# Kernel tuning notes

Hardware: AMD Instinct MI355X
Metric: run time of the kernel (lower is better)

## Reference

```python
"""Hybrid decoder layer with parallel head groups (Hymba-style integration).

One layer, causal at every position:
  h   = RMSNorm(x)
  P   = h @ W_in                         single combined projection, columns partitioned:
        [ pool channels (1024) | q (8x128) | k (8x128) | v (8x128) ]
  A   = multi-scale causal pooling mixer on the pool channels (4 groups, windows 2/4/8/16,
        trailing mean minus token, per-group linear map, per-channel scale)
  B   = dilated sliding-window attention, 8 heads, patterns (128,1),(512,4),(2048,16),
        keys gathered by stride, ALiBi penalty, branches merged by softmax denominators
  x   = x + concat(RMSNorm(A), RMSNorm(B)) @ W_out
  x   = x + relu(RMSNorm(x) @ W_up)^2 @ W_down
  out = RMSNorm(x)
Input x: (BATCH, SEQ, D_MODEL) float32. Output: (BATCH, SEQ, D_MODEL).
"""
import jax, jax.numpy as jnp
from jax import lax

D_MODEL = 2048
BATCH = 2
SEQ = 16384
DEPTH = 1

MIX_WIDTH = D_MODEL
POOL_WIDTH = MIX_WIDTH // 2
POOL_WINDOWS = (2, 4, 8, 16)
POOL_GROUP = POOL_WIDTH // len(POOL_WINDOWS)
ATTN_WIDTH = MIX_WIDTH - POOL_WIDTH
HEAD_DIM = 128
N_HEADS = ATTN_WIDTH // HEAD_DIM
DILATED_PATTERNS = ((128, 1), (512, 4), (2048, 16))
MAX_WINDOW = max(w for w, _ in DILATED_PATTERNS)
Q_BLOCK = 128
IN_WIDTH = POOL_WIDTH + 3 * ATTN_WIDTH
D_FF = 4 * D_MODEL
NORM_EPS = 1e-6


def rmsnorm(x, g):
    xf = x.astype(jnp.float32)
    y = xf * lax.rsqrt(jnp.mean(xf * xf, axis=-1, keepdims=True) + NORM_EPS)
    return (y * g.astype(jnp.float32)).astype(x.dtype)


def alibi_slopes():
    return 2.0 ** (-8.0 * jnp.arange(1, N_HEADS + 1, dtype=jnp.float32) / N_HEADS)


def pool_mixer(u, pool_w, pool_scale):
    B, S, _ = u.shape
    uf = u.astype(jnp.float32)
    cs = jnp.cumsum(uf, axis=1)
    pos = jnp.arange(1, S + 1, dtype=jnp.float32)[None, :, None]
    diffs = []
    for g, w in enumerate(POOL_WINDOWS):
        c = cs[..., g * POOL_GROUP:(g + 1) * POOL_GROUP]
        trailing = c - jnp.pad(c, ((0, 0), (w, 0), (0, 0)))[:, :S]
        mean = trailing / jnp.minimum(pos, float(w))
        diffs.append(mean - uf[..., g * POOL_GROUP:(g + 1) * POOL_GROUP])
    d = jnp.stack(diffs, axis=2).astype(u.dtype)
    y = jnp.einsum('bsgc,gcf->bsgf', d, pool_w).reshape(B, S, POOL_WIDTH)
    return y * pool_scale


def dilated_attention(q, k, v, slopes):
    B, S, H, Dh = q.shape
    scale = Dh ** -0.5
    kp = jnp.pad(k, ((0, 0), (MAX_WINDOW, 0), (0, 0), (0, 0)))
    vp = jnp.pad(v, ((0, 0), (MAX_WINDOW, 0), (0, 0), (0, 0)))
    qi = jnp.arange(Q_BLOCK)

    def block(b0):
        qb = lax.dynamic_slice_in_dim(q, b0, Q_BLOCK, axis=1).astype(jnp.float32) * scale
        kwin = lax.dynamic_slice_in_dim(kp, b0, Q_BLOCK + MAX_WINDOW, axis=1)
        vwin = lax.dynamic_slice_in_dim(vp, b0, Q_BLOCK + MAX_WINDOW, axis=1)
        ms, dens, nums = [], [], []
        for window, dil in DILATED_PATTERNS:
            dist = jnp.arange(window // dil + 1) * dil
            idx = qi[:, None] + MAX_WINDOW - dist[None, :]
            valid = (b0 + qi)[:, None] >= dist[None, :]
            kg = jnp.take(kwin, idx, axis=1).astype(jnp.float32)
            vg = jnp.take(vwin, idx, axis=1).astype(jnp.float32)
            s = jnp.einsum('bqhd,bqjhd->bqhj', qb, kg)
            s = s - slopes[:, None] * dist.astype(jnp.float32)[None, :]
            s = jnp.where(valid[None, :, None, :], s, -jnp.inf)
            m = jnp.max(s, axis=-1)
            p = jnp.exp(s - m[..., None])
            ms.append(m)
            dens.append(jnp.sum(p, axis=-1))
            nums.append(jnp.einsum('bqhj,bqjhd->bqhd', p, vg))
        m_all = jnp.stack(ms)
        w = jnp.exp(m_all - jnp.max(m_all, axis=0))
        den = jnp.sum(w * jnp.stack(dens), axis=0)
        num = jnp.sum(w[..., None] * jnp.stack(nums), axis=0)
        return num / den[..., None]

    starts = jnp.arange(S // Q_BLOCK) * Q_BLOCK
    out = lax.map(block, starts)
    return out.transpose(1, 0, 2, 3, 4).reshape(B, S, H * Dh).astype(q.dtype)


def setup_inputs(seed: int = 0) -> dict:
    key = jax.random.key(seed)
    ks = jax.random.split(key, 12)
    f32 = jnp.float32
    x = jax.random.normal(ks[0], (BATCH, SEQ, D_MODEL), f32)
    norm_mix_g = 1.0 + 0.05 * jax.random.normal(ks[1], (DEPTH, D_MODEL), f32)
    w_in = jax.random.normal(ks[2], (DEPTH, D_MODEL, IN_WIDTH), f32) * D_MODEL ** -0.5
    pool_w = jax.random.normal(ks[3], (DEPTH, len(POOL_WINDOWS), POOL_GROUP, POOL_GROUP), f32) * POOL_GROUP ** -0.5
    pool_scale = 1.0 + 0.1 * jax.random.normal(ks[4], (DEPTH, POOL_WIDTH), f32)
    pool_out_norm_g = 1.0 + 0.05 * jax.random.normal(ks[5], (DEPTH, POOL_WIDTH), f32)
    attn_out_norm_g = 1.0 + 0.05 * jax.random.normal(ks[6], (DEPTH, ATTN_WIDTH), f32)
    w_out = jax.random.normal(ks[7], (DEPTH, MIX_WIDTH, D_MODEL), f32) * MIX_WIDTH ** -0.5
    norm_mlp_g = 1.0 + 0.05 * jax.random.normal(ks[8], (DEPTH, D_MODEL), f32)
    w_up = jax.random.normal(ks[9], (DEPTH, D_MODEL, D_FF), f32) * D_MODEL ** -0.5
    w_down = jax.random.normal(ks[10], (DEPTH, D_FF, D_MODEL), f32) * D_FF ** -0.5
    norm_final_g = 1.0 + 0.05 * jax.random.normal(ks[11], (D_MODEL,), f32)
    return {"x": x, "norm_mix_g": norm_mix_g, "w_in": w_in, "pool_w": pool_w,
            "pool_scale": pool_scale, "pool_out_norm_g": pool_out_norm_g,
            "attn_out_norm_g": attn_out_norm_g, "w_out": w_out, "norm_mlp_g": norm_mlp_g,
            "w_up": w_up, "w_down": w_down, "norm_final_g": norm_final_g}


def reference(x, norm_mix_g, w_in, pool_w, pool_scale, pool_out_norm_g, attn_out_norm_g,
              w_out, norm_mlp_g, w_up, w_down, norm_final_g):
    B, S, _ = x.shape
    slopes = alibi_slopes()
    for l in range(DEPTH):
        h = rmsnorm(x, norm_mix_g[l])
        proj = h @ w_in[l]
        u = proj[..., :POOL_WIDTH]
        qkv = proj[..., POOL_WIDTH:].reshape(B, S, 3, N_HEADS, HEAD_DIM)
        y_pool = rmsnorm(pool_mixer(u, pool_w[l], pool_scale[l]), pool_out_norm_g[l])
        y_attn = rmsnorm(dilated_attention(qkv[:, :, 0], qkv[:, :, 1], qkv[:, :, 2], slopes),
                         attn_out_norm_g[l])
        x = x + jnp.concatenate([y_pool, y_attn], axis=-1) @ w_out[l]
        h = rmsnorm(x, norm_mlp_g[l])
        x = x + jnp.square(jax.nn.relu(h @ w_up[l])) @ w_down[l]
    return rmsnorm(x, norm_final_g)
```

## Files before the change

kernel.hip:

```cpp
#include <hip/hip_runtime.h>
#include <hip/hip_cooperative_groups.h>
#include <cstdio>
#include <cstdint>
#include <cmath>
namespace cg = cooperative_groups;
namespace pg8 {
#define PG8_LAS __attribute__((address_space(3)))
typedef unsigned short bf16_t;
typedef short bf16x8 __attribute__((ext_vector_type(8)));
typedef float f32x4 __attribute__((ext_vector_type(4)));
typedef unsigned u32x4 __attribute__((ext_vector_type(4)));
constexpr int BM = 256, BK = 64, HALF = 128, HTB = HALF * BK * 2  , STAGE_BYTES = 8 * HTB, NXCD = 8, WGM = 8;

__host__ __device__ __forceinline__ int lds_byte(int r, int c) { const int st = (r >> 4) * 2 + (c >> 5), rr = r & 15, cc = c & 31, ob = rr * 64 + cc * 2; return st * 1024 + (ob ^ (((ob >> 9) & 1) << 5)); }
__host__ __device__ __forceinline__ void stage_rc(int b, int& R, int& C) { const int st = b / 1024, sb = b % 1024, swz = sb ^ (((sb >> 9) & 1) << 5); R = (st >> 1) * 16 + swz / 64; C = (st & 1) * 32 + (swz % 64) / 2; }
__host__ __device__ __forceinline__ int perm32(int rho) { const int n = rho >> 4, i = rho & 15; return 8 * (i >> 2) + 4 * n + (i & 3); }

struct Unit { int pm, pn; };
struct Gemm { const bf16_t* A; const bf16_t* Bt; int M, N, K; };

struct StaticOrder {
    int nM, nN, nwg, G, c;
    __host__ __device__ void init(int M, int N, int G_, int c_) { nM = M / BM; nN = N / BM; nwg = nM * nN; G = G_; c = c_; }
    __host__ __device__ bool next(int i, Unit& u) const {
// ... 188 lines not shown
    const float* base; float* out; int ldc;
    __device__ __forceinline__ void operator()(const f32x4 (&acc)[2][2][4][2], const Unit& u, int wr, int wc, int fr, int fq) const {
        const int col0 = u.pn * BM + wc * 32 + 4 * fq;
#pragma unroll
        for (int ai = 0; ai < 2; ++ai)
#pragma unroll
            for (int m = 0; m < 4; ++m) { const int r = ai * HALF + wr * 64 + m * 16 + fr; const size_t off = (size_t)(u.pm * BM + r) * ldc + col0;
#pragma unroll
                for (int bj = 0; bj < 2; ++bj)
#pragma unroll
                    for (int n = 0; n < 2; ++n) { const f32x4 bs = *(const f32x4*)(base + off + bj * HALF + n * 16); *(f32x4*)(out + off + bj * HALF + n * 16) = bs + acc[ai][bj][m][n]; } }
    }
};
}

constexpr int BATCH = 2, SEQ = 16384, DM = 2048, M = BATCH * SEQ;
constexpr int POOLW = 1024, ATTW = 1024, NHEAD = 8, HD = 128, INW = 4096, DFF = 8192;
constexpr float EPS = 1e-6f;
constexpr float QSCALE = 0.08838834764831845f * 1.4426950408889634f;
constexpr float LOG2E = 1.4426950408889634f;
constexpr int NWAVES = 8, NTHREADS = 512;

constexpr size_t MiB = 1u << 20;
constexpr size_t WS_WCAT = 2 * MiB;
constexpr size_t WS_WOUT = 18 * MiB;
constexpr size_t WS_WUP = 26 * MiB;
constexpr size_t WS_WDN = 58 * MiB;
constexpr size_t WS_XN = 96 * MiB;
constexpr size_t WS_PROJ = 224 * MiB;
constexpr size_t WS_CAT = 480 * MiB;
constexpr size_t WS_OPART = 608 * MiB;
constexpr size_t WS_ML = 800 * MiB;
constexpr size_t WS_H = 224 * MiB;
constexpr size_t WS_END = 806 * MiB;

constexpr int RING_BYTES = 131072;
constexpr int LDS_BYTES = 147456;

#define LAS __attribute__((address_space(3)))
typedef unsigned short bf16;
typedef unsigned v4u __attribute__((ext_vector_type(4)));
typedef unsigned v2u __attribute__((ext_vector_type(2)));
typedef float f32x4 __attribute__((ext_vector_type(4)));
typedef float f32x2 __attribute__((ext_vector_type(2)));
typedef float f32x16 __attribute__((ext_vector_type(16)));
typedef short bf16x8 __attribute__((ext_vector_type(8)));
typedef short s16x4 __attribute__((ext_vector_type(4)));

__device__ __forceinline__ unsigned f2bf(float f) { unsigned u = __builtin_bit_cast(unsigned, f); return (u + 0x7fffu + ((u >> 16) & 1u)) >> 16; }
__device__ __forceinline__ unsigned pk2(float lo, float hi) { return f2bf(lo) | (f2bf(hi) << 16); }
__device__ __forceinline__ float bflo(unsigned w) { return __builtin_bit_cast(float, w << 16); }
__device__ __forceinline__ float bfhi(unsigned w) { return __builtin_bit_cast(float, w & 0xffff0000u); }
__device__ __forceinline__ float wave_sum(float v) {
#pragma unroll
    for (int o = 1; o < 64; o <<= 1) v += __shfl_xor(v, o);
    return v;
}

__device__ __forceinline__ void p0_transpose_item(const float* W, int ldw, int K, int N, bf16* WT, int row_off, int nscale, float sc, LAS float* scr, int item, int lane) {
    const int nblk = N / 32, kb = item / nblk, nb = item % nblk, k0 = 64 * kb, n0 = 32 * nb;
    const float s = (n0 < nscale) ? sc : 1.0f;
#pragma unroll 8
    for (int i = 0; i < 32; ++i) { const int kk = 2 * i + (lane >> 5); scr[kk * 33 + (lane & 31)] = W[(size_t)(k0 + kk) * ldw + n0 + (lane & 31)] * s; }
    asm volatile("s_waitcnt lgkmcnt(0)" ::: "memory");
    const int c = lane & 7;
#pragma unroll
    for (int j = 0; j < 4; ++j) { const int n = (lane >> 3) + 8 * j; const LAS float* sp = scr + (8 * c) * 33 + n;
        v4u o; o.x = pk2(sp[0 * 33], sp[1 * 33]); o.y = pk2(sp[2 * 33], sp[3 * 33]); o.z = pk2(sp[4 * 33], sp[5 * 33]); o.w = pk2(sp[6 * 33], sp[7 * 33]);
        *(v4u*)(WT + (size_t)(row_off + n0 + n) * K + k0 + 8 * c) = o; }
    asm volatile("s_waitcnt lgkmcnt(0)" ::: "memory");
}
template <bool BF> __device__ __forceinline__ void rms_row(const float* xrow, const float* g, void* orow, int lane) {
    const f32x4* xr = (const f32x4*)xrow + lane; const f32x4* gr = (const f32x4*)g + lane;
    f32x4 v[8]; float s = 0.f;
#pragma unroll
    for (int j = 0; j < 8; ++j) { v[j] = xr[64 * j]; s += (v[j].x * v[j].x + v[j].y * v[j].y) + (v[j].z * v[j].z + v[j].w * v[j].w); }
    const float rstd = 1.0f / sqrtf(wave_sum(s) * (1.0f / DM) + EPS);
#pragma unroll
    for (int j = 0; j < 8; ++j) { const f32x4 gg = gr[64 * j]; const f32x4 o = v[j] * rstd * gg;
        if (BF) { v2u w; w.x = pk2(o.x, o.y); w.y = pk2(o.z, o.w); ((v2u*)orow)[64 * j + lane] = w; }
        else ((f32x4*)orow)[64 * j + lane] = o; }
}

constexpr int VSTRIDE = 272;
constexpr int VTILE_BYTES = 32 * VSTRIDE;
__device__ __forceinline__ int crow(int r, int hi) { return (r & 3) + 8 * (r >> 2) + 4 * hi; }
__device__ __forceinline__ s16x4 vtr(const LAS char* p) { typedef short v4i16_t __attribute__((ext_vector_type(4))); return __builtin_bit_cast(s16x4, __builtin_amdgcn_ds_read_tr16_b64_v4i16((LAS v4i16_t*)p)); }

__device__ __forceinline__ void attn_wave_unit(const bf16* __restrict__ proj, bf16* __restrict__ opart, f32x2* __restrict__ ml, int wu, LAS char* vl, int lane) {
    const int p = wu >> 13, rem = wu & 8191, bh = rem >> 9, b = bh >> 3, h = bh & 7, blk = rem & 511;
    const int ls = 2 * p, r = blk >> (9 - ls), ib = blk & ((512 >> ls) - 1);
    const int q = lane & 31, hi = lane >> 5;
    const size_t rowbase = (size_t)b * SEQ + r;
    const size_t qrow = rowbase + ((size_t)(ib * 32 + q) << ls);
    bf16x8 qf[8];
    { const bf16* Qp = proj + qrow * INW + POOLW + h * HD + 8 * hi;
#pragma unroll
      for (int s = 0; s < 8; ++s) qf[s] = *(const bf16x8*)(Qp + 16 * s); }
    float m = -1e30f, l = 0.f;
    f32x16 o[4];
#pragma unroll
    for (int c = 0; c < 4; ++c)
#pragma unroll
        for (int e = 0; e < 16; ++e) o[c][e] = 0.f;
    const float sl = __builtin_amdgcn_exp2f(-(float)(h + 1)) * LOG2E * (float)(1 << ls);
    const LAS char* vrd = vl + (4 * hi + ((lane & 15) >> 2)) * VSTRIDE + (16 * ((lane >> 4) & 1) + 4 * (lane & 3)) * 2;
    LAS char* vwr = vl + (lane >> 4) * VSTRIDE + (lane & 15) * 16;
    const int kt0 = ib >= 4 ? 0 : 4 - ib;
    for (int kt = kt0; kt < 5; ++kt) {
        const int ik0 = ib * 32 - 128 + 32 * kt;
        bf16x8 kf[8];
        { const bf16* Kp = proj + (rowbase + ((size_t)(ik0 + q) << ls)) * INW + POOLW + ATTW + h * HD + 8 * hi;
#pragma unroll
          for (int s = 0; s < 8; ++s) kf[s] = *(const bf16x8*)(Kp + 16 * s); }
        v4u vv[8];
        { const bf16* Vp = proj + (rowbase + ((size_t)(ik0 + (lane >> 4)) << ls)) * INW + POOLW + 2 * ATTW + h * HD + (lane & 15) * 8;
#pragma unroll
          for (int j = 0; j < 8; ++j) vv[j] = *(const v4u*)(Vp + ((size_t)(4 * j) << ls) * INW); }
        f32x16 s;
#pragma unroll
        for (int e = 0; e < 16; ++e) s[e] = 0.f;
#pragma unroll
        for (int ss = 0; ss < 8; ++ss) s = __builtin_amdgcn_mfma_f32_32x32x16_bf16(kf[ss], qf[ss], s, 0, 0, 0);
        const int dbase = q + 128 - 32 * kt;
        float mx = -INFINITY;
#pragma unroll
        for (int e = 0; e < 16; ++e) { const int dl = dbase - crow(e, hi); float v = s[e] - sl * (float)dl; v = (dl < 0 || dl > 128) ? -INFINITY : v; s[e] = v; mx = fmaxf(mx, v); }
        mx = fmaxf(mx, __shfl_xor(mx, 32));
        const float mn = fmaxf(m, mx), alpha = __builtin_amdgcn_exp2f(m - mn);
        m = mn;
        float ps = 0.f;
#pragma unroll
        for (int e = 0; e < 16; ++e) { s[e] = __builtin_amdgcn_exp2f(s[e] - mn); ps += s[e]; }
        l = l * alpha + ps;
#pragma unroll
        for (int c = 0; c < 4; ++c)
#pragma unroll
            for (int e = 0; e < 16; ++e) o[c][e] *= alpha;
        v4u pw0, pw1;
        pw0.x = pk2(s[0], s[1]); pw0.y = pk2(s[2], s[3]); pw0.z = pk2(s[4], s[5]); pw0.w = pk2(s[6], s[7]);
        pw1.x = pk2(s[8], s[9]); pw1.y = pk2(s[10], s[11]); pw1.z = pk2(s[12], s[13]); pw1.w = pk2(s[14], s[15]);
        const bf16x8 pf0 = __builtin_bit_cast(bf16x8, pw0), pf1 = __builtin_bit_cast(bf16x8, pw1);
#pragma unroll
        for (int j = 0; j < 8; ++j) *(LAS v4u*)(vwr + 4 * j * VSTRIDE) = vv[j];
        asm volatile("s_waitcnt lgkmcnt(0)" ::: "memory");
#pragma unroll
        for (int c = 0; c < 4; ++c) {
            const s16x4 a0 = vtr(vrd + c * 64), a1 = vtr(vrd + c * 64 + 8 * VSTRIDE);
            const s16x4 b0 = vtr(vrd + c * 64 + 16 * VSTRIDE), b1 = vtr(vrd + c * 64 + 24 * VSTRIDE);
            const bf16x8 vf0 = (bf16x8){a0[0], a0[1], a0[2], a0[3], a1[0], a1[1], a1[2], a1[3]};
            const bf16x8 vf1 = (bf16x8){b0[0], b0[1], b0[2], b0[3], b1[0], b1[1], b1[2], b1[3]};
            o[c] = __builtin_amdgcn_mfma_f32_32x32x16_bf16(vf0, pf0, o[c], 0, 0, 0);
            o[c] = __builtin_amdgcn_mfma_f32_32x32x16_bf16(vf1, pf1, o[c], 0, 0, 0);
        }
        asm volatile("s_waitcnt lgkmcnt(0)" ::: "memory");
    }
    const float lt = l + __shfl_xor(l, 32), inv = 1.0f / lt;
    bf16* Op = opart + ((size_t)p * M + qrow) * ATTW + h * HD + 4 * hi;
#pragma unroll
    for (int c = 0; c < 4; ++c)
#pragma unroll
        for (int g4 = 0; g4 < 4; ++g4) { v2u w; w.x = pk2(o[c][4 * g4] * inv, o[c][4 * g4 + 1] * inv); w.y = pk2(o[c][4 * g4 + 2] * inv, o[c][4 * g4 + 3] * inv);
            *(v2u*)(Op + 32 * c + 8 * g4) = w; }
    if (hi == 0) ml[((size_t)p * M + qrow) * NHEAD + h] = (f32x2){m, lt};
}

__device__ __forceinline__ void merge_row(const bf16* __restrict__ proj, const bf16* __restrict__ opart, const f32x2* __restrict__ ml, const float* __restrict__ gp, const float* __restrict__ ga,
                                          bf16* __restrict__ cat, int row, int lane) {
    const int t = row & (SEQ - 1), c0 = lane * 16;
    float y[16];
    {
        const int w = 2 << (lane >> 4), cnt = (t + 1 < w) ? t + 1 : w;
        float acc[16], z0[16];
#pragma unroll
        for (int j = 0; j < 16; ++j) { acc[j] = 0.f; z0[j] = 0.f; }
        for (int i = 0; i < 16; ++i) {
            if (i < cnt) {
                const v4u* zp = (const v4u*)(proj + (size_t)(row - i) * INW + c0);
                const v4u a = zp[0], b = zp[1];
                float f[16] = {bflo(a.x), bfhi(a.x), bflo(a.y), bfhi(a.y), bflo(a.z), bfhi(a.z), bflo(a.w), bfhi(a.w), bflo(b.x), bfhi(b.x), bflo(b.y), bfhi(b.y), bflo(b.z), bfhi(b.z), bflo(b.w), bfhi(b.w)};
#pragma unroll
                for (int j = 0; j < 16; ++j) { acc[j] += f[j]; if (i == 0) z0[j] = f[j]; }
            }
        }
        const float ic = 1.0f / (float)cnt;
#pragma unroll
        for (int j = 0; j < 16; ++j) y[j] = acc[j] * ic - z0[j];
    }
    {
        float ss = 0.f;
#pragma unroll
        for (int j = 0; j < 16; ++j) ss += y[j] * y[j];
        const float rstd = 1.0f / sqrtf(wave_sum(ss) * (1.0f / POOLW) + EPS);
        const f32x4* g4 = (const f32x4*)(gp + c0);
        v4u o0, o1; const f32x4 ga0 = g4[0], ga1 = g4[1], ga2 = g4[2], ga3 = g4[3];
        o0.x = pk2(y[0] * rstd * ga0.x, y[1] * rstd * ga0.y); o0.y = pk2(y[2] * rstd * ga0.z, y[3] * rstd * ga0.w);
        o0.z = pk2(y[4] * rstd * ga1.x, y[5] * rstd * ga1.y); o0.w = pk2(y[6] * rstd * ga1.z, y[7] * rstd * ga1.w);
        o1.x = pk2(y[8] * rstd * ga2.x, y[9] * rstd * ga2.y); o1.y = pk2(y[10] * rstd * ga2.z, y[11] * rstd * ga2.w);
        o1.z = pk2(y[12] * rstd * ga3.x, y[13] * rstd * ga3.y); o1.w = pk2(y[14] * rstd * ga3.z, y[15] * rstd * ga3.w);
        v4u* cp = (v4u*)(cat + (size_t)row * DM + c0); cp[0] = o0; cp[1] = o1;
    }
    {
// ... 15 lines not shown
        }
        float ss = 0.f;
#pragma unroll
        for (int j = 0; j < 16; ++j) ss += y[j] * y[j];
        const float rstd = 1.0f / sqrtf(wave_sum(ss) * (1.0f / ATTW) + EPS);
        const f32x4* g4 = (const f32x4*)(ga + c0);
        v4u o0, o1; const f32x4 ga0 = g4[0], ga1 = g4[1], ga2 = g4[2], ga3 = g4[3];
        o0.x = pk2(y[0] * rstd * ga0.x, y[1] * rstd * ga0.y); o0.y = pk2(y[2] * rstd * ga0.z, y[3] * rstd * ga0.w);
        o0.z = pk2(y[4] * rstd * ga1.x, y[5] * rstd * ga1.y); o0.w = pk2(y[6] * rstd * ga1.z, y[7] * rstd * ga1.w);
        o1.x = pk2(y[8] * rstd * ga2.x, y[9] * rstd * ga2.y); o1.y = pk2(y[10] * rstd * ga2.z, y[11] * rstd * ga2.w);
        o1.z = pk2(y[12] * rstd * ga3.x, y[13] * rstd * ga3.y); o1.w = pk2(y[14] * rstd * ga3.z, y[15] * rstd * ga3.w);
        v4u* cp = (v4u*)(cat + (size_t)row * DM + POOLW + c0); cp[0] = o0; cp[1] = o1;
    }
}

#ifndef MK_N_LAUNCHES
#define MK_N_LAUNCHES 1
#endif
constexpr int N_PHASES = 9;
struct Args { const float* in[12]; float* out; unsigned char* ws; int ph_lo, ph_hi; };

__global__ void __launch_bounds__(NTHREADS, 2) fwd_mega(Args args) {
    extern __shared__ __attribute__((aligned(16))) unsigned char lds_raw[];
    LAS unsigned char* lds = (LAS unsigned char*)lds_raw;
    const int tid = threadIdx.x, lane = tid & 63, wave = __builtin_amdgcn_readfirstlane(tid >> 6);
    const int G = gridDim.x, bx = blockIdx.x;
    const int gw = bx * NWAVES + wave, NGW = G * NWAVES;
    unsigned char* ws = args.ws;
    const float* x = args.in[0]; const float* g_mix = args.in[1]; const float* w_in = args.in[2]; const float* pool_w = args.in[3]; const float* pool_scale = args.in[4];
    const float* g_pool = args.in[5]; const float* g_attn = args.in[6]; const float* w_out = args.in[7]; const float* g_mlp = args.in[8]; const float* w_up = args.in[9];
    const float* w_down = args.in[10]; const float* g_fin = args.in[11];
    float* out = args.out;
    bf16* WCAT = (bf16*)(ws + WS_WCAT); bf16* WOUT = (bf16*)(ws + WS_WOUT); bf16* WUP = (bf16*)(ws + WS_WUP); bf16* WDN = (bf16*)(ws + WS_WDN);
    bf16* XN = (bf16*)(ws + WS_XN); bf16* PROJ = (bf16*)(ws + WS_PROJ); bf16* CAT = (bf16*)(ws + WS_CAT); bf16* OPART = (bf16*)(ws + WS_OPART);
    f32x2* ML = (f32x2*)(ws + WS_ML); bf16* HB = (bf16*)(ws + WS_H);
    const int lo = args.ph_lo, hi = args.ph_hi;
#define IN(k) (lo <= (k) && (k) < hi)
#define SEAM(k) do { if (IN(k) && IN((k) + 1)) cg::this_grid().sync(); } while (0)

    if (IN(0)) {
        {
            LAS float* wt = (LAS float*)lds;
            const int f = tid & 255, kh = tid >> 8;
            for (int tile = bx; tile < 512; tile += G) {
                const int g = tile >> 7, k0 = (tile & 127) * 16;
#pragma unroll
                for (int j = 0; j < 8; ++j) { const int idx = tid + 512 * j, kk = idx >> 8, c = idx & 255; wt[kk * 256 + c] = w_in[(size_t)(k0 + kk) * INW + g * 256 + c]; }
                __syncthreads();
                float acc[8];
#pragma unroll
                for (int kk = 0; kk < 8; ++kk) acc[kk] = 0.f;
                const float* pw = pool_w + (size_t)g * 65536 + f;
                for (int c = 0; c < 256; c += 4) {
                    const float p0 = pw[(c + 0) * 256], p1 = pw[(c + 1) * 256], p2 = pw[(c + 2) * 256], p3 = pw[(c + 3) * 256];
#pragma unroll
                    for (int kk = 0; kk < 8; ++kk) { const f32x4 v = *(const LAS f32x4*)(wt + (8 * kh + kk) * 256 + c); acc[kk] += (p0 * v.x + p1 * v.y) + (p2 * v.z + p3 * v.w); }
                }
                const float sc = pool_scale[g * 256 + f];
                v4u o; o.x = pk2(acc[0] * sc, acc[1] * sc); o.y = pk2(acc[2] * sc, acc[3] * sc); o.z = pk2(acc[4] * sc, acc[5] * sc); o.w = pk2(acc[6] * sc, acc[7] * sc);
                *(v4u*)(WCAT + (size_t)(g * 256 + f) * DM + k0 + 8 * kh) = o;
                __syncthreads();
            }
        }
        {
            LAS float* scr = (LAS float*)(lds + wave * 16384);
            constexpr int I_QKV = (DM / 64) * (3 * ATTW / 32), I_O = (DM / 64) * (DM / 32), I_U = (DM / 64) * (DFF / 32), I_D = (DFF / 64) * (DM / 32);
            for (int it = gw; it < I_QKV + I_O + I_U + I_D; it += NGW) {
                int r = it;
                if (r < I_QKV) { p0_transpose_item(w_in + POOLW, INW, DM, 3 * ATTW, WCAT, POOLW, ATTW, QSCALE, scr, r, lane); continue; } r -= I_QKV;
                if (r < I_O) { p0_transpose_item(w_out, DM, DM, DM, WOUT, 0, 0, 1.f, scr, r, lane); continue; } r -= I_O;
                if (r < I_U) { p0_transpose_item(w_up, DFF, DM, DFF, WUP, 0, 0, 1.f, scr, r, lane); continue; } r -= I_U;
                p0_transpose_item(w_down, DM, DFF, DM, WDN, 0, 0, 1.f, scr, r, lane);
            }
        }
        for (int m = gw; m < M; m += NGW) rms_row<true>(x + (size_t)m * DM, g_mix, XN + (size_t)m * DM, lane);
    }
    SEAM(0);
    if (IN(1)) {
        __syncthreads();
        pg8::Gemm g{XN, WCAT, M, INW, DM}; pg8::StaticOrder S; S.init(M, INW, G, bx);
        pg8::EpiBf16Act<0> E{PROJ, INW};
        pg8::gemm_phase<pg8::EpiBf16Act<0>, pg8::StaticOrder, PG8_ALIGN, PG8_SP2>(lds, g, S, E);
    }
    SEAM(1);
    if (IN(2)) {
        LAS char* vl = (LAS char*)lds + wave * VTILE_BYTES;
        for (int u = bx; u < 3072; u += G) attn_wave_unit(PROJ, OPART, ML, u * 8 + wave, vl, lane);
    }
    SEAM(2);
    if (IN(3)) {
        for (int m = gw; m < M; m += NGW) merge_row(PROJ, OPART, ML, g_pool, g_attn, CAT, m, lane);
    }
    SEAM(3);
    if (IN(4)) {
        __syncthreads();
        pg8::Gemm g{CAT, WOUT, M, DM, DM}; pg8::StaticOrder S; S.init(M, DM, G, bx);
        pg8::EpiResF32 E{x, out, DM};
        pg8::gemm_phase<pg8::EpiResF32, pg8::StaticOrder, PG8_ALIGN, PG8_SP2>(lds, g, S, E);
    }
    SEAM(4);
    if (IN(5)) {
        for (int m = gw; m < M; m += NGW) rms_row<true>(out + (size_t)m * DM, g_mlp, XN + (size_t)m * DM, lane);
    }
    SEAM(5);
    if (IN(6)) {
        __syncthreads();
        pg8::Gemm g{XN, WUP, M, DFF, DM}; pg8::StaticOrder S; S.init(M, DFF, G, bx);
        pg8::EpiBf16Act<2> E{HB, DFF};
        pg8::gemm_phase<pg8::EpiBf16Act<2>, pg8::StaticOrder, PG8_ALIGN, PG8_SP2>(lds, g, S, E);
    }
    SEAM(6);
    if (IN(7)) {
        __syncthreads();
        pg8::Gemm g{HB, WDN, M, DM, DFF}; pg8::StaticOrder S; S.init(M, DM, G, bx);
        pg8::EpiResF32 E{out, out, DM};
        pg8::gemm_phase<pg8::EpiResF32, pg8::StaticOrder, PG8_ALIGN, PG8_SP2>(lds, g, S, E);
    }
    SEAM(7);
    if (IN(8)) {
        for (int m = gw; m < M; m += NGW) rms_row<false>(out + (size_t)m * DM, g_fin, out + (size_t)m * DM, lane);
    }
#undef IN
#undef SEAM
}

extern "C" void kernel_launch(void* const* d_in, const int* in_sizes, int n_in, void* d_out, int out_size, void* d_ws, size_t ws_size, hipStream_t stream) {
    static int grid = 0;
    if (grid == 0) {
        if (n_in != 12 || in_sizes[0] != M * DM || out_size != M * DM || ws_size < WS_END) { fprintf(stderr, "kernel_launch: unexpected shapes (n_in %d, in0 %d, out %d, ws %zu); nothing launched\n", n_in, n_in > 0 ? in_sizes[0] : -1, out_size, ws_size); grid = -1; return; }
        int dev = 0, cus = 0, per_cu = 0;
        if (hipGetDevice(&dev) != hipSuccess || hipDeviceGetAttribute(&cus, hipDeviceAttributeMultiprocessorCount, dev) != hipSuccess) { fprintf(stderr, "kernel_launch: device query failed\n"); grid = -1; return; }
        if (hipFuncSetAttribute((const void*)fwd_mega, hipFuncAttributeMaxDynamicSharedMemorySize, LDS_BYTES) != hipSuccess) { fprintf(stderr, "kernel_launch: hipFuncSetAttribute failed\n"); grid = -1; return; }
        if (hipOccupancyMaxActiveBlocksPerMultiprocessor(&per_cu, (const void*)fwd_mega, NTHREADS, LDS_BYTES) != hipSuccess || per_cu < 1) { fprintf(stderr, "kernel_launch: occupancy query gave %d\n", per_cu); per_cu = 1; }
        (void)hipGetLastError();
// ... 19 lines not shown
```

Measured before the change: 3.390 ms.

## Restructure attention into workgroup-level DMA-pipelined units, add XCD-aware grid barrier

Attention now runs one workgroup per 32 query blocks. K/V tiles stream into swizzled LDS slots through a ring of global_load_lds DMAs shared by the workgroup's waves, replacing per-wave register loads and LDS staging. The proj buffer row pitch is padded to spread LDS and cache bank traffic. The ALiBi math is folded into fma form with masking only on the edge tiles, and the bf16 packs use v_cvt_pk_bf16_f32. The cooperative grid sync between phases is replaced by a hierarchical per-XCD atomic barrier. Weight transpose loads and the pool-mixer loops are vectorised, and probe macros are added; the custom barrier adds spin and timeout risk.

Measured after the change: 3.200 ms. 5.6% less time.

```diff
diff --git a/kernel.hip b/kernel.hip
--- a/kernel.hip
+++ b/kernel.hip
@@ -226,25 +226,37 @@
 };
 }
 
+namespace pg8 {
+template <int REPN> struct RepOrder {
+    StaticOrder b;
+    __host__ __device__ void init(int M, int N, int G_, int c_) { b.init(M, N, G_, c_); }
+    __host__ __device__ bool next(int i, Unit& u) const { return b.next(i / REPN, u); }
+    __device__ __forceinline__ void a_ready(const Unit&) const {}
+    __device__ __forceinline__ void done(const Unit&) const {}
+};
+}
 constexpr int BATCH = 2, SEQ = 16384, DM = 2048, M = BATCH * SEQ;
 constexpr int POOLW = 1024, ATTW = 1024, NHEAD = 8, HD = 128, INW = 4096, DFF = 8192;
+constexpr int PP = INW + 136;
 constexpr float EPS = 1e-6f;
 constexpr float QSCALE = 0.08838834764831845f * 1.4426950408889634f;
 constexpr float LOG2E = 1.4426950408889634f;
 constexpr int NWAVES = 8, NTHREADS = 512;
 
 constexpr size_t MiB = 1u << 20;
+constexpr size_t WS_BAR = 16384;
 constexpr size_t WS_WCAT = 2 * MiB;
 constexpr size_t WS_WOUT = 18 * MiB;
 constexpr size_t WS_WUP = 26 * MiB;
 constexpr size_t WS_WDN = 58 * MiB;
 constexpr size_t WS_XN = 96 * MiB;
 constexpr size_t WS_PROJ = 224 * MiB;
-constexpr size_t WS_CAT = 480 * MiB;
-constexpr size_t WS_OPART = 608 * MiB;
-constexpr size_t WS_ML = 800 * MiB;
+constexpr size_t WS_CAT = 496 * MiB;
+constexpr size_t WS_OPART = 624 * MiB;
+constexpr size_t WS_ML = 816 * MiB;
 constexpr size_t WS_H = 224 * MiB;
-constexpr size_t WS_END = 806 * MiB;
+constexpr size_t WS_END = 822 * MiB;
+static_assert(WS_PROJ + (size_t)M * PP * 2 <= WS_CAT, "proj fits");
 
 constexpr int RING_BYTES = 131072;
 constexpr int LDS_BYTES = 147456;
@@ -272,8 +284,11 @@
 __device__ __forceinline__ void p0_transpose_item(const float* W, int ldw, int K, int N, bf16* WT, int row_off, int nscale, float sc, LAS float* scr, int item, int lane) {
     const int nblk = N / 32, kb = item / nblk, nb = item % nblk, k0 = 64 * kb, n0 = 32 * nb;
     const float s = (n0 < nscale) ? sc : 1.0f;
-#pragma unroll 8
-    for (int i = 0; i < 32; ++i) { const int kk = 2 * i + (lane >> 5); scr[kk * 33 + (lane & 31)] = W[(size_t)(k0 + kk) * ldw + n0 + (lane & 31)] * s; }
+    f32x4 wv[8];
+#pragma unroll
+    for (int i = 0; i < 8; ++i) wv[i] = *(const f32x4*)(W + (size_t)(k0 + 8 * i + (lane >> 3)) * ldw + n0 + 4 * (lane & 7));
+#pragma unroll
+    for (int i = 0; i < 8; ++i) { LAS float* d = scr + (8 * i + (lane >> 3)) * 33 + 4 * (lane & 7); d[0] = wv[i].x * s; d[1] = wv[i].y * s; d[2] = wv[i].z * s; d[3] = wv[i].w * s; }
     asm volatile("s_waitcnt lgkmcnt(0)" ::: "memory");
     const int c = lane & 7;
 #pragma unroll
@@ -294,87 +309,149 @@
         else ((f32x4*)orow)[64 * j + lane] = o; }
 }
 
-constexpr int VSTRIDE = 272;
-constexpr int VTILE_BYTES = 32 * VSTRIDE;
+constexpr int TILE_B = 8192;
+constexpr int WAVE_LDS = 2 * TILE_B;
 __device__ __forceinline__ int crow(int r, int hi) { return (r & 3) + 8 * (r >> 2) + 4 * hi; }
+__device__ __forceinline__ int swz16(int row) { return ((row & 3) << 2) | ((row >> 2) & 3); }
 __device__ __forceinline__ s16x4 vtr(const LAS char* p) { typedef short v4i16_t __attribute__((ext_vector_type(4))); return __builtin_bit_cast(s16x4, __builtin_amdgcn_ds_read_tr16_b64_v4i16((LAS v4i16_t*)p)); }
-
-__device__ __forceinline__ void attn_wave_unit(const bf16* __restrict__ proj, bf16* __restrict__ opart, f32x2* __restrict__ ml, int wu, LAS char* vl, int lane) {
-    const int p = wu >> 13, rem = wu & 8191, bh = rem >> 9, b = bh >> 3, h = bh & 7, blk = rem & 511;
-    const int ls = 2 * p, r = blk >> (9 - ls), ib = blk & ((512 >> ls) - 1);
+__device__ __forceinline__ unsigned cvtpk(float lo, float hi) { unsigned r; asm("v_cvt_pk_bf16_f32 %0, %1, %2" : "=v"(r) : "v"(lo), "v"(hi)); return r; }
+
+constexpr int ATT_P = 3, ATT_R = 4, ATT_STEPS = 36, SLOT_B = 2 * TILE_B, OST_OFF = ATT_R * SLOT_B;
+__device__ __forceinline__ void attn_wg_unit(const bf16* __restrict__ proj, bf16* __restrict__ opart, f32x2* __restrict__ ml, int wgu, LAS char* lds, int wave, int lane, const int pv) {
+    const int p = wgu >> 8, rem = wgu & 255, bh = rem >> 4, b = bh >> 3, h = bh & 7, blk0 = (rem & 15) * 32;
+    const int ls = 2 * p, r = blk0 >> (9 - ls), ib0 = blk0 & ((512 >> ls) - 1);
     const int q = lane & 31, hi = lane >> 5;
     const size_t rowbase = (size_t)b * SEQ + r;
-    const size_t qrow = rowbase + ((size_t)(ib * 32 + q) << ls);
+    const float sl = __builtin_amdgcn_exp2f(-(float)(h + 1)) * LOG2E * (float)(1 << ls);
+    const float b4 = sl * (float)(4 * hi);
+    LAS char* ost = lds + OST_OFF + wave * TILE_B;
+    const int lr = lane >> 4, c0 = (lane & 15) ^ (lr << 2);
+    const int swzq = swz16(q);
+    const int kb = q * 256 + 16 * (hi ^ swzq);
+    const int qq = (lane & 15) >> 2, pp = lane & 3, bk = (lane >> 4) & 1;
+    const int vb = TILE_B + (4 * hi + qq) * 256 + 8 * (pp & 1) + 16 * ((2 * bk + (pp >> 1)) ^ hi ^ (qq << 2));
+    const int ob = q * 256 + 8 * hi + 16 * swzq;
+    const size_t rstep = ((size_t)PP * 2) << ls;
+    const char* KVu = (const char*)(proj + rowbase * PP + POOLW + ATTW + h * HD) + (size_t)(4 * wave) * rstep;
+    const unsigned voff = (unsigned)((((size_t)lr << ls) * PP + (c0 ^ (wave & 3)) * 8) * 2);
+    const int kbmax = (512 >> ls) - 1;
+#define ATT_DMA(t_) do { int kbi_ = ib0 - 4 + (t_); kbi_ = kbi_ < 0 ? 0 : (kbi_ > kbmax ? kbmax : kbi_); if (pv == 3) kbi_ = 0; const char* ub_ = KVu + (size_t)(kbi_ * 32) * rstep + voff; \
+        LAS char* sl_ = lds + ((t_) & (ATT_R - 1)) * SLOT_B + wave * 1024; \
+        __builtin_amdgcn_global_load_lds((const unsigned*)ub_, (LAS unsigned*)sl_, 16, 0, 0); \
+        __builtin_amdgcn_global_load_lds((const unsigned*)(ub_ + ATTW * 2), (LAS unsigned*)(sl_ + TILE_B), 16, 0, 0); } while (0)
+    const char* Qu = (const char*)(proj + rowbase * PP + POOLW + h * HD);
+    unsigned voffq[4];
+#pragma unroll
+    for (int x = 0; x < 4; ++x) voffq[x] = (unsigned)((((size_t)lr << ls) * PP + (c0 ^ x) * 8) * 2);
+#define ATT_QDMA(j_) do { const char* uq_ = Qu + (size_t)((ib0 + (j_)) * 32) * rstep; _Pragma("unroll") for (int jj_ = 0; jj_ < 8; ++jj_) \
+        __builtin_amdgcn_global_load_lds((const unsigned*)(uq_ + (size_t)(4 * jj_) * rstep + voffq[jj_ & 3]), (LAS unsigned*)(ost + jj_ * 1024), 16, 0, 0); } while (0)
+    asm volatile("s_waitcnt lgkmcnt(0)" ::: "memory");
+    __builtin_amdgcn_s_barrier();
+    asm volatile("" ::: "memory");
+    int jcur = wave;
+    ATT_QDMA(jcur);
+    ATT_DMA(0); ATT_DMA(1); ATT_DMA(2);
     bf16x8 qf[8];
-    { const bf16* Qp = proj + qrow * INW + POOLW + h * HD + 8 * hi;
-#pragma unroll
-      for (int s = 0; s < 8; ++s) qf[s] = *(const bf16x8*)(Qp + 16 * s); }
+#pragma unroll
+    for (int s = 0; s < 8; ++s) qf[s] = (bf16x8){0, 0, 0, 0, 0, 0, 0, 0};
     float m = -1e30f, l = 0.f;
     f32x16 o[4];
 #pragma unroll
     for (int c = 0; c < 4; ++c)
 #pragma unroll
         for (int e = 0; e < 16; ++e) o[c][e] = 0.f;
-    const float sl = __builtin_amdgcn_exp2f(-(float)(h + 1)) * LOG2E * (float)(1 << ls);
-    const LAS char* vrd = vl + (4 * hi + ((lane & 15) >> 2)) * VSTRIDE + (16 * ((lane >> 4) & 1) + 4 * (lane & 3)) * 2;
-    LAS char* vwr = vl + (lane >> 4) * VSTRIDE + (lane & 15) * 16;
-    const int kt0 = ib >= 4 ? 0 : 4 - ib;
-    for (int kt = kt0; kt < 5; ++kt) {
-        const int ik0 = ib * 32 - 128 + 32 * kt;
-        bf16x8 kf[8];
-        { const bf16* Kp = proj + (rowbase + ((size_t)(ik0 + q) << ls)) * INW + POOLW + ATTW + h * HD + 8 * hi;
-#pragma unroll
-          for (int s = 0; s < 8; ++s) kf[s] = *(const bf16x8*)(Kp + 16 * s); }
-        v4u vv[8];
-        { const bf16* Vp = proj + (rowbase + ((size_t)(ik0 + (lane >> 4)) << ls)) * INW + POOLW + 2 * ATTW + h * HD + (lane & 15) * 8;
-#pragma unroll
-          for (int j = 0; j < 8; ++j) vv[j] = *(const v4u*)(Vp + ((size_t)(4 * j) << ls) * INW); }
-        f32x16 s;
-#pragma unroll
-        for (int e = 0; e < 16; ++e) s[e] = 0.f;
-#pragma unroll
-        for (int ss = 0; ss < 8; ++ss) s = __builtin_amdgcn_mfma_f32_32x32x16_bf16(kf[ss], qf[ss], s, 0, 0, 0);
-        const int dbase = q + 128 - 32 * kt;
-        float mx = -INFINITY;
-#pragma unroll
-        for (int e = 0; e < 16; ++e) { const int dl = dbase - crow(e, hi); float v = s[e] - sl * (float)dl; v = (dl < 0 || dl > 128) ? -INFINITY : v; s[e] = v; mx = fmaxf(mx, v); }
-        mx = fmaxf(mx, __shfl_xor(mx, 32));
-        const float mn = fmaxf(m, mx), alpha = __builtin_amdgcn_exp2f(m - mn);
-        m = mn;
-        float ps = 0.f;
-#pragma unroll
-        for (int e = 0; e < 16; ++e) { s[e] = __builtin_amdgcn_exp2f(s[e] - mn); ps += s[e]; }
-        l = l * alpha + ps;
-#pragma unroll
-        for (int c = 0; c < 4; ++c)
-#pragma unroll
-            for (int e = 0; e < 16; ++e) o[c][e] *= alpha;
-        v4u pw0, pw1;
-        pw0.x = pk2(s[0], s[1]); pw0.y = pk2(s[2], s[3]); pw0.z = pk2(s[4], s[5]); pw0.w = pk2(s[6], s[7]);
-        pw1.x = pk2(s[8], s[9]); pw1.y = pk2(s[10], s[11]); pw1.z = pk2(s[12], s[13]); pw1.w = pk2(s[14], s[15]);
-        const bf16x8 pf0 = __builtin_bit_cast(bf16x8, pw0), pf1 = __builtin_bit_cast(bf16x8, pw1);
-#pragma unroll
-        for (int j = 0; j < 8; ++j) *(LAS v4u*)(vwr + 4 * j * VSTRIDE) = vv[j];
-        asm volatile("s_waitcnt lgkmcnt(0)" ::: "memory");
-#pragma unroll
-        for (int c = 0; c < 4; ++c) {
-            const s16x4 a0 = vtr(vrd + c * 64), a1 = vtr(vrd + c * 64 + 8 * VSTRIDE);
-            const s16x4 b0 = vtr(vrd + c * 64 + 16 * VSTRIDE), b1 = vtr(vrd + c * 64 + 24 * VSTRIDE);
-            const bf16x8 vf0 = (bf16x8){a0[0], a0[1], a0[2], a0[3], a1[0], a1[1], a1[2], a1[3]};
-            const bf16x8 vf1 = (bf16x8){b0[0], b0[1], b0[2], b0[3], b1[0], b1[1], b1[2], b1[3]};
-            o[c] = __builtin_amdgcn_mfma_f32_32x32x16_bf16(vf0, pf0, o[c], 0, 0, 0);
-            o[c] = __builtin_amdgcn_mfma_f32_32x32x16_bf16(vf1, pf1, o[c], 0, 0, 0);
+    for (int t = 0; t < ATT_STEPS; ++t) {
+        asm volatile("s_waitcnt vmcnt(4)" ::: "memory");
+        __builtin_amdgcn_s_barrier();
+        asm volatile("" ::: "memory");
+        ATT_DMA(t + ATT_P);
+        const int kt = t - jcur;
+        if (kt >= 0 && kt <= 4) {
+            if (ib0 - 4 + t >= 0 && pv != 4) {
+                const LAS char* slot = lds + (t & (ATT_R - 1)) * SLOT_B;
+                if (kt == 0 || t == 4 - ib0) {
+#pragma unroll
+                    for (int ss = 0; ss < 8; ++ss) qf[ss] = *(const LAS bf16x8*)(ost + (kb ^ (32 * ss)));
+                }
+                bf16x8 kf[8];
+#pragma unroll
+                for (int ss = 0; ss < 8; ++ss) kf[ss] = *(const LAS bf16x8*)(slot + (kb ^ (32 * ss)));
+                f32x16 s;
+#pragma unroll
+                for (int e = 0; e < 16; ++e) s[e] = 0.f;
+#pragma unroll
+                for (int ss = 0; ss < 8; ++ss) s = __builtin_amdgcn_mfma_f32_32x32x16_bf16(kf[ss], qf[ss], s, 0, 0, 0);
+                const int dbase = q + 128 - 32 * kt;
+                float mx = -INFINITY;
+                if (kt == 0 || kt == 4) {
+#pragma unroll
+                    for (int e = 0; e < 16; ++e) { const int dl = dbase - crow(e, hi); float v = __builtin_fmaf(sl, (float)((e & 3) + 8 * (e >> 2)), s[e]); v = (dl < 0 || dl > 128) ? -INFINITY : v; s[e] = v; mx = fmaxf(mx, v); }
+                } else {
+#pragma unroll
+                    for (int e = 0; e < 16; ++e) { const float v = __builtin_fmaf(sl, (float)((e & 3) + 8 * (e >> 2)), s[e]); s[e] = v; mx = fmaxf(mx, v); }
+                }
+                mx += b4;
+                mx = fmaxf(mx, __shfl_xor(mx, 32));
+                const float sd = sl * (float)dbase;
+                const float mn = fmaxf(m, mx - sd), alpha = __builtin_amdgcn_exp2f(m - mn);
+                m = mn;
+                const float sh = mn + sd - b4;
+                float ps = 0.f;
+#pragma unroll
+                for (int e = 0; e < 16; ++e) { s[e] = __builtin_amdgcn_exp2f(s[e] - sh); ps += s[e]; }
+                l = l * alpha + ps;
+#pragma unroll
+                for (int c = 0; c < 4; ++c)
+#pragma unroll
+                    for (int e = 0; e < 16; ++e) o[c][e] *= alpha;
+                v4u pw0, pw1;
+                pw0.x = cvtpk(s[0], s[1]); pw0.y = cvtpk(s[2], s[3]); pw0.z = cvtpk(s[4], s[5]); pw0.w = cvtpk(s[6], s[7]);
+                pw1.x = cvtpk(s[8], s[9]); pw1.y = cvtpk(s[10], s[11]); pw1.z = cvtpk(s[12], s[13]); pw1.w = cvtpk(s[14], s[15]);
+                const bf16x8 pf0 = __builtin_bit_cast(bf16x8, pw0), pf1 = __builtin_bit_cast(bf16x8, pw1);
+#pragma unroll
+                for (int ch = 0; ch < 2; ++ch) {
+                    s16x4 vr[2][4];
+#pragma unroll
+                    for (int c2 = 0; c2 < 2; ++c2)
+#pragma unroll
+                        for (int kk = 0; kk < 4; ++kk) vr[c2][kk] = vtr(slot + ((vb ^ (16 * ((4 * (2 * ch + c2)) ^ (2 * (kk & 1))))) + 2048 * kk));
+#pragma unroll
+                    for (int c2 = 0; c2 < 2; ++c2) { const int c = 2 * ch + c2;
+                        const bf16x8 vf0 = (bf16x8){vr[c2][0][0], vr[c2][0][1], vr[c2][0][2], vr[c2][0][3], vr[c2][1][0], vr[c2][1][1], vr[c2][1][2], vr[c2][1][3]};
+                        const bf16x8 vf1 = (bf16x8){vr[c2][2][0], vr[c2][2][1], vr[c2][2][2], vr[c2][2][3], vr[c2][3][0], vr[c2][3][1], vr[c2][3][2], vr[c2][3][3]};
+                        o[c] = __builtin_amdgcn_mfma_f32_32x32x16_bf16(vf0, pf0, o[c], 0, 0, 0);
+                        o[c] = __builtin_amdgcn_mfma_f32_32x32x16_bf16(vf1, pf1, o[c], 0, 0, 0); }
+                }
+                asm volatile("s_waitcnt lgkmcnt(0)" ::: "memory");
+            }
+            if (kt == 4) {
+                const float lt = l + __shfl_xor(l, 32), inv = 1.0f / lt;
+                const size_t qrow = rowbase + ((size_t)((ib0 + jcur) * 32 + q) << ls);
+#pragma unroll
+                for (int c = 0; c < 4; ++c)
+#pragma unroll
+                    for (int g4 = 0; g4 < 4; ++g4) { v2u w; w.x = cvtpk(o[c][4 * g4] * inv, o[c][4 * g4 + 1] * inv); w.y = cvtpk(o[c][4 * g4 + 2] * inv, o[c][4 * g4 + 3] * inv);
+                        *(LAS v2u*)(ost + (ob ^ (16 * (4 * c + g4)))) = w; }
+                asm volatile("s_waitcnt lgkmcnt(0)" ::: "memory");
+                bf16* Ob = opart + ((size_t)p * M + rowbase) * ATTW + h * HD;
+                if (pv == 0)
+#pragma unroll
+                for (int j = 0; j < 8; ++j) { const v4u w = *(const LAS v4u*)(ost + j * 1024 + lane * 16);
+                    *(v4u*)(Ob + ((size_t)((ib0 + jcur) * 32 + 4 * j + lr) << ls) * ATTW + (c0 ^ (j & 3)) * 8) = w; }
+                if (hi == 0 && pv == 0) ml[((size_t)p * M + qrow) * NHEAD + h] = (f32x2){m, lt};
+                asm volatile("s_waitcnt lgkmcnt(0)" ::: "memory");
+                jcur += 8;
+                if (jcur < 32) ATT_QDMA(jcur);
+                m = -1e30f; l = 0.f;
+#pragma unroll
+                for (int c = 0; c < 4; ++c)
+#pragma unroll
+                    for (int e = 0; e < 16; ++e) o[c][e] = 0.f;
+            }
         }
-        asm volatile("s_waitcnt lgkmcnt(0)" ::: "memory");
-    }
-    const float lt = l + __shfl_xor(l, 32), inv = 1.0f / lt;
-    bf16* Op = opart + ((size_t)p * M + qrow) * ATTW + h * HD + 4 * hi;
-#pragma unroll
-    for (int c = 0; c < 4; ++c)
-#pragma unroll
-        for (int g4 = 0; g4 < 4; ++g4) { v2u w; w.x = pk2(o[c][4 * g4] * inv, o[c][4 * g4 + 1] * inv); w.y = pk2(o[c][4 * g4 + 2] * inv, o[c][4 * g4 + 3] * inv);
-            *(v2u*)(Op + 32 * c + 8 * g4) = w; }
-    if (hi == 0) ml[((size_t)p * M + qrow) * NHEAD + h] = (f32x2){m, lt};
+    }
+#undef ATT_DMA
+#undef ATT_QDMA
 }
 
 __device__ __forceinline__ void merge_row(const bf16* __restrict__ proj, const bf16* __restrict__ opart, const f32x2* __restrict__ ml, const float* __restrict__ gp, const float* __restrict__ ga,
@@ -383,21 +460,25 @@
     float y[16];
     {
         const int w = 2 << (lane >> 4), cnt = (t + 1 < w) ? t + 1 : w;
-        float acc[16], z0[16];
-#pragma unroll
-        for (int j = 0; j < 16; ++j) { acc[j] = 0.f; z0[j] = 0.f; }
-        for (int i = 0; i < 16; ++i) {
-            if (i < cnt) {
-                const v4u* zp = (const v4u*)(proj + (size_t)(row - i) * INW + c0);
-                const v4u a = zp[0], b = zp[1];
+        float acc[16];
+#pragma unroll
+        for (int j = 0; j < 16; ++j) acc[j] = 0.f;
+#pragma unroll
+        for (int hb = 0; hb < 2; ++hb) {
+            v4u za[8], zb[8];
+#pragma unroll
+            for (int i = 0; i < 8; ++i) { const int ii = 8 * hb + i; const v4u* zp = (const v4u*)(proj + (size_t)(row - (ii < cnt ? ii : 0)) * PP + c0); za[i] = zp[0]; zb[i] = zp[1]; }
+#pragma unroll
+            for (int i = 0; i < 8; ++i) {
+                const int ii = 8 * hb + i; const v4u a = za[i], b = zb[i]; const float mk = (ii == 0) ? -(float)(cnt - 1) : ((ii < cnt) ? 1.0f : 0.0f);
                 float f[16] = {bflo(a.x), bfhi(a.x), bflo(a.y), bfhi(a.y), bflo(a.z), bfhi(a.z), bflo(a.w), bfhi(a.w), bflo(b.x), bfhi(b.x), bflo(b.y), bfhi(b.y), bflo(b.z), bfhi(b.z), bflo(b.w), bfhi(b.w)};
 #pragma unroll
-                for (int j = 0; j < 16; ++j) { acc[j] += f[j]; if (i == 0) z0[j] = f[j]; }
+                for (int j = 0; j < 16; ++j) acc[j] += mk * f[j];
             }
         }
         const float ic = 1.0f / (float)cnt;
 #pragma unroll
-        for (int j = 0; j < 16; ++j) y[j] = acc[j] * ic - z0[j];
+        for (int j = 0; j < 16; ++j) y[j] = acc[j] * ic;
     }
     {
         float ss = 0.f;
@@ -443,10 +524,91 @@
     }
 }
 
+#define XB_TMO      128
+#define XB_XCNT(j)  (256  + 64 * (j))
+#define XB_XSUB(j)  (1280 + 64 * (j))
+#define XB_XGEN(j)  (2304 + 64 * (j))
+#define XB_TOP      3328
+#define XB_TOPGEN   3392
+#define XCD_BAR_WORDS 3456
+#define XB_SPIN_CAP (1u << 18)
+
+__device__ __forceinline__ unsigned xb_ld(unsigned* p)              { return __hip_atomic_load(p, __ATOMIC_RELAXED, __HIP_MEMORY_SCOPE_AGENT); }
+__device__ __forceinline__ unsigned xb_add(unsigned* p, unsigned v) { return __hip_atomic_fetch_add(p, v, __ATOMIC_RELAXED, __HIP_MEMORY_SCOPE_AGENT); }
+__device__ __forceinline__ unsigned xb_xcc_id() { return (unsigned)__builtin_amdgcn_s_getreg((3 << 11) | 20) & 0xFu; }
+#define XB_SPIN(cond, bar) do { unsigned _sp = 0; while (cond) { __builtin_amdgcn_s_sleep(1); \
+    if ((++_sp & 255u) == 0u) { if (xb_ld(&(bar)[XB_TMO])) break; if (_sp > XB_SPIN_CAP) { atomicAdd(&(bar)[XB_TMO], 1u); break; } } } } while (0)
+
+struct XcdBarrier {
+    unsigned* bar; unsigned x;
+    volatile LAS unsigned* st;
+};
+
+__device__ __forceinline__ XcdBarrier xcd_barrier_post(unsigned* bar, volatile LAS unsigned* st) {
+    XcdBarrier b; b.bar = bar; b.x = xb_xcc_id(); b.st = st;
+    if (threadIdx.x == 0) (void)xb_add(&bar[XB_XCNT(b.x)], 1u);
+    return b;
+}
+__device__ __forceinline__ void xcd_barrier_complete(unsigned* bar, unsigned x, unsigned& nloc, unsigned& nx) {
+    const unsigned G = gridDim.x * gridDim.y * gridDim.z;
+    unsigned sum, cnt, mine, sp = 0u;
+    for (;;) {
+        sum = 0u; cnt = 0u; mine = 0u;
+#pragma unroll
+        for (unsigned j = 0; j < 16; ++j) { const unsigned c = xb_ld(&bar[XB_XCNT(j)]); sum += c; cnt += (c > 0u) ? 1u : 0u; mine = (j == x) ? c : mine; }
+        if (sum == G) break;
+        __builtin_amdgcn_s_sleep(1);
+        if ((++sp & 255u) == 0u) { if (xb_ld(&bar[XB_TMO])) break; if (sp > XB_SPIN_CAP) { atomicAdd(&bar[XB_TMO], 1u); break; } }
+    }
+    nloc = mine > 0u ? mine : 1u; nx = cnt > 0u ? cnt : 1u;
+}
+
+__device__ __forceinline__ void xcd_barrier(const XcdBarrier& b) {
+    asm volatile("s_waitcnt vmcnt(0)" ::: "memory");
+    __syncthreads();
+    if (threadIdx.x == 0) {
+        unsigned* bar = b.bar;
+        __builtin_amdgcn_s_waitcnt(0);
+        unsigned nloc = b.st[0], nx = b.st[1];
+        if (nloc == 0u) { xcd_barrier_complete(bar, b.x, nloc, nx); b.st[0] = nloc; b.st[1] = nx; }
+        const unsigned old = xb_add(&bar[XB_XSUB(b.x)], 1u);
+        const unsigned gen = old / nloc;
+        if (old + 1u == (gen + 1u) * nloc) {
+            __builtin_amdgcn_fence(__ATOMIC_RELEASE, "agent");
+            asm volatile("s_waitcnt vmcnt(0)" ::: "memory");
+            const unsigned og = xb_add(&bar[XB_TOP], 1u);
+            const unsigned tg = og / nx;
+            if (og + 1u == (tg + 1u) * nx) xb_add(&bar[XB_TOPGEN], 1u);
+            else XB_SPIN(xb_ld(&bar[XB_TOPGEN]) == tg, bar);
+            __builtin_amdgcn_fence(__ATOMIC_ACQUIRE, "agent");
+            xb_add(&bar[XB_XGEN(b.x)], 1u);
+            asm volatile("s_waitcnt vmcnt(0)" ::: "memory");
+        } else {
+            XB_SPIN(xb_ld(&bar[XB_XGEN(b.x)]) == gen, bar);
+            __builtin_amdgcn_fence(__ATOMIC_ACQUIRE, "agent");
+            asm volatile("s_waitcnt vmcnt(0)" ::: "memory");
+        }
+    }
+    __syncthreads();
+}
+
 #ifndef MK_N_LAUNCHES
 #define MK_N_LAUNCHES 1
 #endif
 constexpr int N_PHASES = 9;
+#ifndef PROBE_SYNC
+#define PROBE_SYNC 0
+#endif
+#ifndef PROBE_GEMM
+#define PROBE_GEMM -1
+#endif
+#ifndef PROBE_VAR
+#define PROBE_VAR 0
+#endif
+#ifndef PROBE_REP
+#define PROBE_REP -1
+#endif
+#define REP(k) for (int rep_ = 0; rep_ < ((PROBE_REP) == (k) ? 2 : 1); ++rep_)
 struct Args { const float* in[12]; float* out; unsigned char* ws; int ph_lo, ph_hi; };
 
 __global__ void __launch_bounds__(NTHREADS, 2) fwd_mega(Args args) {
@@ -465,9 +627,17 @@
     f32x2* ML = (f32x2*)(ws + WS_ML); bf16* HB = (bf16*)(ws + WS_H);
     const int lo = args.ph_lo, hi = args.ph_hi;
 #define IN(k) (lo <= (k) && (k) < hi)
-#define SEAM(k) do { if (IN(k) && IN((k) + 1)) cg::this_grid().sync(); } while (0)
-
-    if (IN(0)) {
+#define SEAM(k) do { if (IN(k) && IN((k) + 1)) { if ((k) == 0) { cg::this_grid().sync(); xbar = xcd_barrier_post((unsigned*)(ws + WS_BAR), (volatile LAS unsigned*)(lds + RING_BYTES + 320)); } else xcd_barrier(xbar); } } while (0)
+    XcdBarrier xbar; xbar.bar = (unsigned*)(ws + WS_BAR); xbar.x = 0; xbar.st = (volatile LAS unsigned*)(lds + RING_BYTES + 320);
+    if (lo == 0 && hi == N_PHASES) {
+        if (bx == 0) for (int i = tid; i < XCD_BAR_WORDS; i += NTHREADS) __hip_atomic_store((unsigned*)(ws + WS_BAR) + i, 0u, __ATOMIC_RELAXED, __HIP_MEMORY_SCOPE_AGENT);
+        if (tid < 2) ((volatile LAS unsigned*)(lds + RING_BYTES + 320))[tid] = 0u;
+        __syncthreads();
+    }
+
+    if (IN(0)) REP(0) {
+        const int pv0 = rep_ == 0 ? 0 : PROBE_VAR;
+        if (pv0 == 0 || pv0 == 1)
         {
             LAS float* wt = (LAS float*)lds;
             const int f = tid & 255, kh = tid >> 8;
@@ -480,10 +650,14 @@
 #pragma unroll
                 for (int kk = 0; kk < 8; ++kk) acc[kk] = 0.f;
                 const float* pw = pool_w + (size_t)g * 65536 + f;
-                for (int c = 0; c < 256; c += 4) {
-                    const float p0 = pw[(c + 0) * 256], p1 = pw[(c + 1) * 256], p2 = pw[(c + 2) * 256], p3 = pw[(c + 3) * 256];
-#pragma unroll
-                    for (int kk = 0; kk < 8; ++kk) { const f32x4 v = *(const LAS f32x4*)(wt + (8 * kh + kk) * 256 + c); acc[kk] += (p0 * v.x + p1 * v.y) + (p2 * v.z + p3 * v.w); }
+                for (int cb = 0; cb < 256; cb += 32) {
+                    float pv_[32];
+#pragma unroll
+                    for (int i = 0; i < 32; ++i) pv_[i] = pw[(cb + i) * 256];
+#pragma unroll
+                    for (int i = 0; i < 32; i += 4)
+#pragma unroll
+                        for (int kk = 0; kk < 8; ++kk) { const f32x4 v = *(const LAS f32x4*)(wt + (8 * kh + kk) * 256 + cb + i); acc[kk] += (pv_[i] * v.x + pv_[i + 1] * v.y) + (pv_[i + 2] * v.z + pv_[i + 3] * v.w); }
                 }
                 const float sc = pool_scale[g * 256 + f];
                 v4u o; o.x = pk2(acc[0] * sc, acc[1] * sc); o.y = pk2(acc[2] * sc, acc[3] * sc); o.z = pk2(acc[4] * sc, acc[5] * sc); o.w = pk2(acc[6] * sc, acc[7] * sc);
@@ -491,6 +665,7 @@
                 __syncthreads();
             }
         }
+        if (pv0 == 0 || pv0 == 2)
         {
             LAS float* scr = (LAS float*)(lds + wave * 16384);
             constexpr int I_QKV = (DM / 64) * (3 * ATTW / 32), I_O = (DM / 64) * (DM / 32), I_U = (DM / 64) * (DFF / 32), I_D = (DFF / 64) * (DM / 32);
@@ -502,51 +677,54 @@
                 p0_transpose_item(w_down, DM, DFF, DM, WDN, 0, 0, 1.f, scr, r, lane);
             }
         }
+        if (pv0 == 0 || pv0 == 3)
         for (int m = gw; m < M; m += NGW) rms_row<true>(x + (size_t)m * DM, g_mix, XN + (size_t)m * DM, lane);
     }
     SEAM(0);
-    if (IN(1)) {
+    for (int xs_ = 0; xs_ < PROBE_SYNC; ++xs_) cg::this_grid().sync();
+    if (IN(1)) REP(1) {
         __syncthreads();
-        pg8::Gemm g{XN, WCAT, M, INW, DM}; pg8::StaticOrder S; S.init(M, INW, G, bx);
-        pg8::EpiBf16Act<0> E{PROJ, INW};
-        pg8::gemm_phase<pg8::EpiBf16Act<0>, pg8::StaticOrder, PG8_ALIGN, PG8_SP2>(lds, g, S, E);
+        pg8::Gemm g{XN, WCAT, M, INW, DM}; pg8::RepOrder<(PROBE_GEMM == 1 ? 2 : 1)> S; S.init(M, INW, G, bx);
+        pg8::EpiBf16Act<0> E{PROJ, PP};
+        pg8::gemm_phase<pg8::EpiBf16Act<0>, pg8::RepOrder<(PROBE_GEMM == 1 ? 2 : 1)>, PG8_ALIGN, PG8_SP2>(lds, g, S, E);
     }
     SEAM(1);
-    if (IN(2)) {
-        LAS char* vl = (LAS char*)lds + wave * VTILE_BYTES;
-        for (int u = bx; u < 3072; u += G) attn_wave_unit(PROJ, OPART, ML, u * 8 + wave, vl, lane);
+    if (IN(2)) REP(2) {
+        for (int u = bx; u < 768; u += G) attn_wg_unit(PROJ, OPART, ML, u, (LAS char*)lds, wave, lane, rep_ == 0 ? 0 : PROBE_VAR);
+        asm volatile("s_waitcnt vmcnt(0)" ::: "memory");
+        __syncthreads();
     }
     SEAM(2);
-    if (IN(3)) {
+    if (IN(3)) REP(3) {
         for (int m = gw; m < M; m += NGW) merge_row(PROJ, OPART, ML, g_pool, g_attn, CAT, m, lane);
     }
     SEAM(3);
-    if (IN(4)) {
+    if (IN(4)) REP(4) {
         __syncthreads();
-        pg8::Gemm g{CAT, WOUT, M, DM, DM}; pg8::StaticOrder S; S.init(M, DM, G, bx);
+        pg8::Gemm g{CAT, WOUT, M, DM, DM}; pg8::RepOrder<(PROBE_GEMM == 4 ? 2 : 1)> S; S.init(M, DM, G, bx);
         pg8::EpiResF32 E{x, out, DM};
-        pg8::gemm_phase<pg8::EpiResF32, pg8::StaticOrder, PG8_ALIGN, PG8_SP2>(lds, g, S, E);
+        pg8::gemm_phase<pg8::EpiResF32, pg8::RepOrder<(PROBE_GEMM == 4 ? 2 : 1)>, PG8_ALIGN, PG8_SP2>(lds, g, S, E);
     }
     SEAM(4);
-    if (IN(5)) {
+    if (IN(5)) REP(5) {
         for (int m = gw; m < M; m += NGW) rms_row<true>(out + (size_t)m * DM, g_mlp, XN + (size_t)m * DM, lane);
     }
     SEAM(5);
-    if (IN(6)) {
+    if (IN(6)) REP(6) {
         __syncthreads();
-        pg8::Gemm g{XN, WUP, M, DFF, DM}; pg8::StaticOrder S; S.init(M, DFF, G, bx);
+        pg8::Gemm g{XN, WUP, M, DFF, DM}; pg8::RepOrder<(PROBE_GEMM == 6 ? 2 : 1)> S; S.init(M, DFF, G, bx);
         pg8::EpiBf16Act<2> E{HB, DFF};
-        pg8::gemm_phase<pg8::EpiBf16Act<2>, pg8::StaticOrder, PG8_ALIGN, PG8_SP2>(lds, g, S, E);
+        pg8::gemm_phase<pg8::EpiBf16Act<2>, pg8::RepOrder<(PROBE_GEMM == 6 ? 2 : 1)>, PG8_ALIGN, PG8_SP2>(lds, g, S, E);
     }
     SEAM(6);
-    if (IN(7)) {
+    if (IN(7)) REP(7) {
         __syncthreads();
         pg8::Gemm g{HB, WDN, M, DM, DFF}; pg8::StaticOrder S; S.init(M, DM, G, bx);
         pg8::EpiResF32 E{out, out, DM};
         pg8::gemm_phase<pg8::EpiResF32, pg8::StaticOrder, PG8_ALIGN, PG8_SP2>(lds, g, S, E);
     }
     SEAM(7);
-    if (IN(8)) {
+    if (IN(8)) REP(8) {
         for (int m = gw; m < M; m += NGW) rms_row<false>(out + (size_t)m * DM, g_fin, out + (size_t)m * DM, lane);
     }
 #undef IN
```
